# Optimization experiments

Measured on AMD Instinct MI355X. Metric: run time of the kernel, lower is better.

The kernel has to match this reference:

```python
"""One inference step of a hybrid diffusion / flow-matching backbone (DEPTH layers).

Every layer: sandwich RMSNorm + adaLN modulation around (1) a parallel-head-group
token-mixing sub-layer and (2) a dense SwiGLU channel mixer. The mixing width
(= D_MODEL) is split into four equal head groups, all reading one combined input
projection of the same normalised, modulated input:
  A chunked spatial-gating MLP (4 groups x 64 ch, 128x128 position mixing per group)
  B short gated convolution (256 ch, centred depthwise width-3 conv)
  C Fourier mixing (4 channel groups x 64 ch, Re 2-D DFT over positions x channels)
  D multi-head latent attention (4 heads, low-rank KV, decoupled 2-D axial rotary key)
Their outputs are concatenated and passed through one output projection.
Context tokens share the weights, are modulated by c_ctx, and read only context;
latent tokens read all latent tokens plus all context tokens (MLA only; the other
mixers treat context and latent as separate sequences).

Inputs:
  x_prompt    (BATCH, SEQ, D_MODEL)                  context tokens of new requests
  x_sample    (DEC_BATCH, DEC_SEQ, D_MODEL)          noisy latent tokens (grid width GRID_W)
  cache_ckv   (DEC_BATCH, DEPTH, PAST_LEN, KV_LORA)  cached normalised MLA KV latents of the context
  cache_krope (DEC_BATCH, DEPTH, PAST_LEN, QK_ROPE)  cached MLA decoupled keys of the context (no position)
  c           (DEC_BATCH, D_MODEL)                   conditioning vectors of the denoising requests
  c_ctx       (D_MODEL,)                             learned context modulation vector
  weights stacked over DEPTH (see setup_inputs).
Output tuple:
  (y_prompt    (BATCH, SEQ, D_MODEL),
   y_sample    (DEC_BATCH, DEC_SEQ, D_MODEL),
   state_ckv   (BATCH, DEPTH, SEQ, KV_LORA),
   state_krope (BATCH, DEPTH, SEQ, QK_ROPE))
"""
import jax, jax.numpy as jnp
from jax import lax

D_MODEL = 1024
BATCH = 32
SEQ = 256
DEPTH = 4
DEC_BATCH = 4
DEC_SEQ = 4096
PAST_LEN = 256

GRID_W = 64
MIX_WIDTH = D_MODEL
GROUP_W = MIX_WIDTH // 4
A_GROUPS = 4
A_CH = GROUP_W // A_GROUPS
CHUNK = 128
B_WIDTH = GROUP_W
CONV_WIDTH = 3
C_GROUPS = 4
C_CH = GROUP_W // C_GROUPS
MLA_HEADS = 4
QK_NOPE = 64
QK_ROPE = 32
V_DIM = 64
Q_LORA = 192
KV_LORA = 128
ROPE_BASE = 10000.0
AXIS_ROPE = QK_ROPE // 2
Q_BLOCK = 128
FF_HIDDEN = ((8 * D_MODEL // 3 + 255) // 256) * 256
EPS = 1e-6
P_A = 2 * GROUP_W
P_B = 3 * B_WIDTH
P_C = GROUP_W
P_D = Q_LORA + KV_LORA + QK_ROPE
P_TOTAL = P_A + P_B + P_C + P_D
SPLITS = [GROUP_W, 2 * GROUP_W, 2 * GROUP_W + B_WIDTH, 2 * GROUP_W + 2 * B_WIDTH,
          2 * GROUP_W + 3 * B_WIDTH, 2 * GROUP_W + 3 * B_WIDTH + P_C]


def rmsnorm(x, g):
    xf = x.astype(jnp.float32)
    y = xf * lax.rsqrt(jnp.mean(xf * xf, axis=-1, keepdims=True) + EPS)
    return (y * g.astype(jnp.float32)).astype(x.dtype)


def modulation(cond, w_ada, b_ada):
    m = jax.nn.silu(cond) @ w_ada + b_ada
    if cond.ndim == 2:
        m = m[:, None, :]
    return jnp.split(m, 6, axis=-1)


def rope_2d_tables(n):
    rows = n // GRID_W
    row = jnp.repeat(jnp.arange(rows, dtype=jnp.float32), GRID_W)
    col = jnp.tile(jnp.arange(GRID_W, dtype=jnp.float32), rows)
    inv = ROPE_BASE ** (-jnp.arange(0, AXIS_ROPE, 2, dtype=jnp.float32) / AXIS_ROPE)
    ang = jnp.stack([row[:, None] * inv, col[:, None] * inv], axis=1)
    return jnp.cos(ang), jnp.sin(ang)


def apply_rope_2d(x, cos, sin):
    xf = x.astype(jnp.float32)
    xr = xf.reshape(*x.shape[:-1], 2, 2, AXIS_ROPE // 2)
    x1, x2 = xr[..., 0, :], xr[..., 1, :]
    extra = x.ndim - 3
    c = cos.reshape(cos.shape[0], *([1] * extra), 2, AXIS_ROPE // 2)
    s = sin.reshape(sin.shape[0], *([1] * extra), 2, AXIS_ROPE // 2)
    out = jnp.stack([x1 * c - x2 * s, x2 * c + x1 * s], axis=-2)
    return out.reshape(x.shape).astype(x.dtype)


def chunk_mlp(u, v, spat_w, spat_b):
    b, n, _ = v.shape
    vr = v.reshape(b, n // CHUNK, CHUNK, A_GROUPS, A_CH)
    mixed = jnp.einsum('gpq,bnqgc->bnpgc', spat_w, vr) + spat_b.T[None, None, :, :, None]
    return u * mixed.reshape(b, n, GROUP_W)


def short_conv(h, gate_b, gate_c, conv_w, conv_b):
    z = gate_c * h
    zp = jnp.pad(z, ((0, 0), (1, 1), (0, 0)))
    y = zp[:, :-2] * conv_w[0] + zp[:, 1:-1] * conv_w[1] + zp[:, 2:] * conv_w[2] + conv_b
    return gate_b * y


def fourier_mix(x):
    b, n, _ = x.shape
    xg = x.astype(jnp.float32).reshape(b, n, C_GROUPS, C_CH)
    y = jnp.fft.fft2(xg, axes=(1, 3), norm='ortho').real
    return y.reshape(b, n, GROUP_W).astype(x.dtype)


def mla_project(pd, g_q_lora, w_uq, g_kv_lora):
    b, n, _ = pd.shape
    cq, ckv, k_rope = jnp.split(pd, [Q_LORA, Q_LORA + KV_LORA], axis=-1)
    q = (rmsnorm(cq, g_q_lora) @ w_uq).reshape(b, n, MLA_HEADS, QK_NOPE + QK_ROPE)
    q_nope, q_rope = q[..., :QK_NOPE], q[..., QK_NOPE:]
    return q_nope, q_rope, rmsnorm(ckv, g_kv_lora), k_rope


def mla_expand(ckv, w_ukv):
    b, n, _ = ckv.shape
    kv = (ckv @ w_ukv).reshape(b, n, MLA_HEADS, QK_NOPE + V_DIM)
    return kv[..., :QK_NOPE], kv[..., QK_NOPE:]


def mla_attend(q_nope, q_rope, k_nope, k_rope, v):
    b, n = q_nope.shape[:2]
    nb = n // Q_BLOCK
    qn_b = q_nope.reshape(b, nb, Q_BLOCK, MLA_HEADS, QK_NOPE).swapaxes(0, 1)
    qr_b = q_rope.reshape(b, nb, Q_BLOCK, MLA_HEADS, QK_ROPE).swapaxes(0, 1)
    scale = (QK_NOPE + QK_ROPE) ** -0.5

    def block(args):
        qn_i, qr_i = args
        s = (jnp.einsum('bqhd,bkhd->bhqk', qn_i, k_nope, preferred_element_type=jnp.float32)
             + jnp.einsum('bqhr,bkr->bhqk', qr_i, k_rope, preferred_element_type=jnp.float32))
        p = jax.nn.softmax(s * scale, axis=-1).astype(v.dtype)
        return jnp.einsum('bhqk,bkhd->bqhd', p, v)

    o = lax.map(block, (qn_b, qr_b))
    return o.swapaxes(0, 1).reshape(b, n, MLA_HEADS * V_DIM)


def swiglu(h, w_gate_up, w_down):
    g, u = jnp.split(h @ w_gate_up, 2, axis=-1)
    return (jax.nn.silu(g) * u) @ w_down


def trunk_layer(x, cond, ctx_ckv, ctx_krope, w_ada, b_ada, g_pre_mix, g_post_mix,
                g_pre_ffn, g_post_ffn, w_in, spat_w, spat_b, conv_w, conv_b,
                g_q_lora, w_uq, g_kv_lora, w_ukv, w_out, w_gate_up, w_down):
    shift1, scale1, gate1, shift2, scale2, gate2 = modulation(cond, w_ada, b_ada)
    h = rmsnorm(x, g_pre_mix) * (1.0 + scale1) + shift1
    pa_u, pa_v, pb_h, pb_b, pb_c, pc, pd = jnp.split(h @ w_in, SPLITS, axis=-1)
    y_a = chunk_mlp(pa_u, pa_v, spat_w, spat_b)
    y_b = short_conv(pb_h, pb_b, pb_c, conv_w, conv_b)
    y_c = fourier_mix(pc)
    q_nope, q_rope, ckv, k_rope = mla_project(pd, g_q_lora, w_uq, g_kv_lora)
    if ctx_ckv is None:
        k_nope, v = mla_expand(ckv, w_ukv)
        y_d = mla_attend(q_nope, q_rope, k_nope, k_rope, v)
    else:
        cos, sin = rope_2d_tables(x.shape[1])
        q_rope = apply_rope_2d(q_rope, cos, sin)
        k_rope = apply_rope_2d(k_rope, cos, sin)
        k_nope, v = mla_expand(jnp.concatenate([ckv, ctx_ckv], axis=1), w_ukv)
        k_rope_all = jnp.concatenate([k_rope, ctx_krope], axis=1)
        y_d = mla_attend(q_nope, q_rope, k_nope, k_rope_all, v)
    mix = jnp.concatenate([y_a, y_b, y_c, y_d], axis=-1) @ w_out
    x = x + gate1 * rmsnorm(mix, g_post_mix)
    h2 = rmsnorm(x, g_pre_ffn) * (1.0 + scale2) + shift2
    x = x + gate2 * rmsnorm(swiglu(h2, w_gate_up, w_down), g_post_ffn)
    return x, ckv, k_rope


def setup_inputs(seed: int = 0) -> dict:
    key = jax.random.key(seed)
    ks = jax.random.split(key, 24)

    def nrm(k, shape, s):
        return jax.random.normal(k, shape, jnp.float32) * s

    return {
        'x_prompt': nrm(ks[0], (BATCH, SEQ, D_MODEL), 1.0),
        'x_sample': nrm(ks[1], (DEC_BATCH, DEC_SEQ, D_MODEL), 1.0),
        'cache_ckv': nrm(ks[2], (DEC_BATCH, DEPTH, PAST_LEN, KV_LORA), 1.0),
        'cache_krope': nrm(ks[3], (DEC_BATCH, DEPTH, PAST_LEN, QK_ROPE), 1.0),
        'c': nrm(ks[4], (DEC_BATCH, D_MODEL), 1.0),
        'c_ctx': nrm(ks[5], (D_MODEL,), 1.0),
        'w_ada': nrm(ks[6], (DEPTH, D_MODEL, 6 * D_MODEL), 0.5 * D_MODEL ** -0.5),
        'b_ada': nrm(ks[7], (DEPTH, 6 * D_MODEL), 0.01),
        'g_pre_mix': 1.0 + nrm(ks[8], (DEPTH, D_MODEL), 0.01),
        'g_post_mix': 1.0 + nrm(ks[9], (DEPTH, D_MODEL), 0.01),
        'g_pre_ffn': 1.0 + nrm(ks[10], (DEPTH, D_MODEL), 0.01),
        'g_post_ffn': 1.0 + nrm(ks[11], (DEPTH, D_MODEL), 0.01),
        'w_in': nrm(ks[12], (DEPTH, D_MODEL, P_TOTAL), D_MODEL ** -0.5),
        'spat_w': nrm(ks[13], (DEPTH, A_GROUPS, CHUNK, CHUNK), CHUNK ** -0.5),
        'spat_b': 1.0 + nrm(ks[14], (DEPTH, A_GROUPS, CHUNK), 0.01),
        'conv_w': nrm(ks[15], (DEPTH, CONV_WIDTH, B_WIDTH), CONV_WIDTH ** -0.5),
        'conv_b': nrm(ks[16], (DEPTH, B_WIDTH), 0.01),
        'g_q_lora': 1.0 + nrm(ks[17], (DEPTH, Q_LORA), 0.01),
        'w_uq': nrm(ks[18], (DEPTH, Q_LORA, MLA_HEADS * (QK_NOPE + QK_ROPE)), Q_LORA ** -0.5),
        'g_kv_lora': 1.0 + nrm(ks[19], (DEPTH, KV_LORA), 0.01),
        'w_ukv': nrm(ks[20], (DEPTH, KV_LORA, MLA_HEADS * (QK_NOPE + V_DIM)), KV_LORA ** -0.5),
        'w_out': nrm(ks[21], (DEPTH, MIX_WIDTH, D_MODEL), MIX_WIDTH ** -0.5),
        'w_gate_up': nrm(ks[22], (DEPTH, D_MODEL, 2 * FF_HIDDEN), D_MODEL ** -0.5),
        'w_down': nrm(ks[23], (DEPTH, FF_HIDDEN, D_MODEL), FF_HIDDEN ** -0.5),
    }


def reference(x_prompt, x_sample, cache_ckv, cache_krope, c, c_ctx, w_ada, b_ada,
              g_pre_mix, g_post_mix, g_pre_ffn, g_post_ffn, w_in, spat_w, spat_b,
              conv_w, conv_b, g_q_lora, w_uq, g_kv_lora, w_ukv, w_out, w_gate_up, w_down):
    y_prompt = x_prompt
    y_sample = x_sample
    ckv_list = []
    krope_list = []
    for l in range(DEPTH):
        lp = (w_ada[l], b_ada[l], g_pre_mix[l], g_post_mix[l], g_pre_ffn[l], g_post_ffn[l],
              w_in[l], spat_w[l], spat_b[l], conv_w[l], conv_b[l], g_q_lora[l], w_uq[l],
              g_kv_lora[l], w_ukv[l], w_out[l], w_gate_up[l], w_down[l])
        y_prompt, ckv_l, krope_l = trunk_layer(y_prompt, c_ctx, None, None, *lp)
        ckv_list.append(ckv_l)
        krope_list.append(krope_l)
        y_sample, _, _ = trunk_layer(y_sample, c, cache_ckv[:, l], cache_krope[:, l], *lp)
    state_ckv = jnp.stack(ckv_list, axis=1)
    state_krope = jnp.stack(krope_list, axis=1)
    return (y_prompt, y_sample, state_ckv, state_krope)
```

## Files before the change

### kernel.hip

```cpp
#include <hip/hip_runtime.h>
#include <hip/hip_cooperative_groups.h>
#include <cstdio>
#include <cstdint>
namespace cg = cooperative_groups;
namespace pg8 {
#define PG8_LAS __attribute__((address_space(3)))
typedef unsigned short bf16_t;
typedef short bf16x8 __attribute__((ext_vector_type(8)));
typedef float f32x4 __attribute__((ext_vector_type(4)));
typedef unsigned u32x4 __attribute__((ext_vector_type(4)));
constexpr int BM = 256, BK = 64, HALF = 128, HTB = HALF * BK * 2  , STAGE_BYTES = 8 * HTB, NXCD = 8, WGM = 8;

__host__ __device__ __forceinline__ int lds_byte(int r, int c) { const int st = (r >> 4) * 2 + (c >> 5), rr = r & 15, cc = c & 31, ob = rr * 64 + cc * 2; return st * 1024 + (ob ^ (((ob >> 9) & 1) << 5)); }
__host__ __device__ __forceinline__ void stage_rc(int b, int& R, int& C) { const int st = b / 1024, sb = b % 1024, swz = sb ^ (((sb >> 9) & 1) << 5); R = (st >> 1) * 16 + swz / 64; C = (st & 1) * 32 + (swz % 64) / 2; }
__host__ __device__ __forceinline__ int perm32(int rho) { const int n = rho >> 4, i = rho & 15; return 8 * (i >> 2) + 4 * n + (i & 3); }

struct Unit { int pm, pn; int kh, nt, koff; };
struct Gemm { const bf16_t* A; const bf16_t* Bt; int M, N, K; };

struct StaticOrder {
    int nM, nN, nwg, G, c;
    __host__ __device__ void init(int M, int N, int G_, int c_) { nM = M / BM; nN = N / BM; nwg = nM * nN; G = G_; c = c_; }
    __host__ __device__ bool next(int i, Unit& u) const {
        const long L = (long)i * G + c; if (L >= nwg) return false;
// ... 410 lines not shown
constexpr int SPLIT_ROW0 = 16384;
__device__ __forceinline__ void load_T(const bf16_t* T, const bf16_t* T1, bool split, int r, int lane, f32x4 (&v)[4]) {
    load_row_bf16(T + (size_t)r * D, lane, v);
    if (split && r >= SPLIT_ROW0) { f32x4 w[4]; load_row_bf16(T1 + (size_t)r * D, lane, w);
#pragma unroll
        for (int j = 0; j < 4; ++j) v[j] = v[j] + w[j]; }
}
__device__ __forceinline__ void phase_norm0(const Ctx& C) {
    const int gw = C.bid * NWAVES + C.wave, NGW = C.G * NWAVES;
    bf16_t* H = (bf16_t*)(C.ws + WS_R1);
    f32x4 xn[4]; load_row_f32(xin_row(C, 0, gw), C.lane, xn);
    for (int r = gw; r < M; r += NGW) { f32x4 x[4];
#pragma unroll
        for (int j = 0; j < 4; ++j) x[j] = xn[j];
        if (r + NGW < M) load_row_f32(xin_row(C, 0, r + NGW), C.lane, xn);
        const int mi = mod_of_row(r);
        norm_mod_store(x, C.p.in[I_GPM], C.mod(0, mi, 1), C.mod(0, mi, 0), H + (size_t)r * D, C.lane); }
}
template <int which  > __device__ __forceinline__ void phase_post(const Ctx& C, int layer) {
    const int gw = C.bid * NWAVES + C.wave, NGW = C.G * NWAVES;
    const bf16_t* T = (const bf16_t*)(C.ws + (which == 0 ? WS_R2 : WS_MLA));
    const bf16_t* T1 = T + (size_t)M * D - (size_t)SPLIT_ROW0 * D;
    const bool split = (C.G == 256);
    bf16_t* H = (bf16_t*)(C.ws + WS_R1);
    const float* gpost = (which == 0 ? C.p.in[I_GPOM] : C.p.in[I_GPOF]) + layer * D;
    const bool do_next = (which == 0) || (layer + 1 < DEPTH);
    const int nl = which == 0 ? layer : layer + 1;
    const float* gnext = (which == 0 ? C.p.in[I_GPF] : C.p.in[I_GPM]) + (nl < DEPTH ? nl : 0) * D;
    f32x4 tn[4], xn[4];
    load_T(T, T1, split, gw, C.lane, tn); load_row_f32(which == 0 ? xin_row(C, layer, gw) : C.p.out + OUT_X + (size_t)gw * D, C.lane, xn);
    for (int r = gw; r < M; r += NGW) {
        const int mi = mod_of_row(r);
        f32x4 t[4], x[4];
#pragma unroll
        for (int j = 0; j < 4; ++j) { t[j] = tn[j]; x[j] = xn[j]; }
        if (r + NGW < M) { const int rn = r + NGW; load_T(T, T1, split, rn, C.lane, tn); load_row_f32(which == 0 ? xin_row(C, layer, rn) : C.p.out + OUT_X + (size_t)rn * D, C.lane, xn); }
        const float rs = row_rstd(t); const float* gate = C.mod(layer, mi, which == 0 ? 2 : 5);
        float* xo = C.p.out + OUT_X + (size_t)r * D;
#pragma unroll
        for (int j = 0; j < 4; ++j) { const int c = 4 * C.lane + 256 * j; const f32x4 gv = *(const f32x4*)(gpost + c), ga = *(const f32x4*)(gate + c);
            x[j] = x[j] + ga * (t[j] * rs * gv); *(f32x4*)(xo + c) = x[j]; }
        if (do_next) norm_mod_store(x, gnext, C.mod(nl, mi, which == 0 ? 4 : 1), C.mod(nl, mi, which == 0 ? 3 : 0), H + (size_t)r * D, C.lane);
    }
}

__device__ __forceinline__ void unit_chunk_mlp(const Ctx& C, int layer, int u) {
    const int chunk = u >> 2, g = u & 3, r0 = chunk * 128;
    const bf16_t* PROJ = (const bf16_t*)(C.ws + WS_R2); bf16_t* MIX = (bf16_t*)(C.ws + WS_R1);
    constexpr int VS = 136;
    LAS bf16_t* Vt = (LAS bf16_t*)C.lds;
    { const int q = C.tid >> 2, c0 = (C.tid & 3) * 16; const bf16_t* src = PROJ + (size_t)(r0 + q) * NP + PC_V + g * 64 + c0;
      const bf16x8 v0 = *(const bf16x8*)src, v1 = *(const bf16x8*)(src + 8);
#pragma unroll
      for (int j = 0; j < 8; ++j) { Vt[(c0 + j) * VS + q] = (bf16_t)v0[j]; Vt[(c0 + 8 + j) * VS + q] = (bf16_t)v1[j]; } }
    __syncthreads();
    const int l15 = C.lane & 15, hq = C.lane >> 4, w = C.wave;
    const bf16_t* Wg = (const bf16_t*)(C.wl(layer) + WL_SP) + (size_t)g * 128 * 128;
    bf16x8 bw[4];
#pragma unroll
    for (int ks = 0; ks < 4; ++ks) bw[ks] = *(const bf16x8*)(Wg + (size_t)(w * 16 + l15) * 128 + ks * 32 + 8 * hq);
    const int p = w * 16 + l15; const float bias = C.p.in[I_SPB][(layer * 4 + g) * 128 + p];
#pragma unroll
    for (int ct = 0; ct < 4; ++ct) {
        f32x4 acc = {0.f, 0.f, 0.f, 0.f};
#pragma unroll
        for (int ks = 0; ks < 4; ++ks) { const bf16x8 a = *(const LAS bf16x8*)(Vt + (ct * 16 + l15) * VS + ks * 32 + 8 * hq); acc = mma16(a, bw[ks], acc); }
        const int cc = g * 64 + ct * 16 + 4 * hq; const u32x2 uw = *(const u32x2*)(PROJ + (size_t)(r0 + p) * NP + PC_U + cc);
        f32x4 o; o[0] = bflo(uw.x) * (acc[0] + bias); o[1] = bfhi(uw.x) * (acc[1] + bias); o[2] = bflo(uw.y) * (acc[2] + bias); o[3] = bfhi(uw.y) * (acc[3] + bias);
        *(u32x2*)(MIX + (size_t)(r0 + p) * D + cc) = pk4(o);
    }
    __syncthreads();
}
__device__ __forceinline__ void unit_conv(const Ctx& C, int layer, int u) {
    const bf16_t* PROJ = (const bf16_t*)(C.ws + WS_R2); bf16_t* MIX = (bf16_t*)(C.ws + WS_R1);
    const float* cw = C.p.in[I_CVW] + layer * 3 * 256; const float* cb = C.p.in[I_CVB] + layer * 256;
    for (int it = 0; it < 8; ++it) {
        const int item = it * NTHREADS + C.tid, t = item >> 5, ch = (item & 31) * 8, r = u * 128 + t;
        const int pos = r < M_CTX ? (r & 255) : ((r - M_CTX) & 4095), len = r < M_CTX ? 256 : 4096;
        const bf16_t* base = PROJ + (size_t)r * NP;
        const bf16x8 h1 = *(const bf16x8*)(base + PC_H + ch), c1 = *(const bf16x8*)(base + PC_C + ch), gb = *(const bf16x8*)(base + PC_B + ch);
        bf16x8 h0 = h1, c0 = c1, h2 = h1, c2 = c1; const bool hasp = pos > 0, hasn = pos < len - 1;
        if (hasp) { h0 = *(const bf16x8*)(base - NP + PC_H + ch); c0 = *(const bf16x8*)(base - NP + PC_C + ch); }
        if (hasn) { h2 = *(const bf16x8*)(base + NP + PC_H + ch); c2 = *(const bf16x8*)(base + NP + PC_C + ch); }
        float o[8];
#pragma unroll
        for (int j = 0; j < 8; ++j) {
            const float z0 = hasp ? bf1((bf16_t)h0[j]) * bf1((bf16_t)c0[j]) : 0.f, z1 = bf1((bf16_t)h1[j]) * bf1((bf16_t)c1[j]), z2 = hasn ? bf1((bf16_t)h2[j]) * bf1((bf16_t)c2[j]) : 0.f;
            const float y = z0 * cw[ch + j] + z1 * cw[256 + ch + j] + z2 * cw[512 + ch + j] + cb[ch + j];
            o[j] = bf1((bf16_t)gb[j]) * y; }
        u32x4 w; w.x = pk2(o[0], o[1]); w.y = pk2(o[2], o[3]); w.z = pk2(o[4], o[5]); w.w = pk2(o[6], o[7]);
        *(u32x4*)(MIX + (size_t)r * D + 256 + ch) = w;
    }
}
__device__ __forceinline__ void unit_fourier_ctx(const Ctx& C, int u) {
    const int s = u >> 2, g = u & 3, l15 = C.lane & 15, hq = C.lane >> 4, w = C.wave;
    const bf16_t* PROJ = (const bf16_t*)(C.ws + WS_R2); bf16_t* MIX = (bf16_t*)(C.ws + WS_R1);
    const bf16_t* F64 = (const bf16_t*)(C.ws + WS_F64); const bf16_t* T256 = (const bf16_t*)(C.ws + WS_T256);
    constexpr int ZS = 520; LAS bf16_t* Zt = (LAS bf16_t*)C.lds;
#pragma unroll
    for (int i = 0; i < 2; ++i) { const int nt = 2 * w + i;
        bf16x8 a[2];
#pragma unroll
        for (int ks = 0; ks < 2; ++ks) a[ks] = *(const bf16x8*)(PROJ + (size_t)(s * 256 + nt * 16 + l15) * NP + PC_F + g * 64 + ks * 32 + 8 * hq);
#pragma unroll
        for (int mt = 0; mt < 8; ++mt) { f32x4 acc = {0.f, 0.f, 0.f, 0.f};
#pragma unroll
            for (int ks = 0; ks < 2; ++ks) { const bf16x8 b = *(const bf16x8*)(F64 + (size_t)(mt * 16 + l15) * 64 + ks * 32 + 8 * hq); acc = mma16(a[ks], b, acc); }
            const int mp = mt * 16 + l15;
            *(LAS u32x2*)(Zt + (mp & 63) * ZS + (mp >> 6) * 256 + nt * 16 + 4 * hq) = pk4(acc); } }
    __syncthreads();
#pragma unroll 1
    for (int i = 0; i < 2; ++i) { const int kt = 2 * w + i;
        f32x4 acc[4];
#pragma unroll
        for (int mt = 0; mt < 4; ++mt) acc[mt] = (f32x4){0.f, 0.f, 0.f, 0.f};
#pragma unroll 8
        for (int ks = 0; ks < 16; ++ks) { const bf16x8 b = *(const bf16x8*)(T256 + (size_t)(kt * 16 + l15) * 512 + ks * 32 + 8 * hq);
#pragma unroll
            for (int mt = 0; mt < 4; ++mt) { const bf16x8 a = *(const LAS bf16x8*)(Zt + (mt * 16 + l15) * ZS + ks * 32 + 8 * hq); acc[mt] = mma16(a, b, acc[mt]); } }
#pragma unroll
        for (int mt = 0; mt < 4; ++mt) *(u32x2*)(MIX + (size_t)(s * 256 + kt * 16 + l15) * D + 512 + g * 64 + mt * 16 + 4 * hq) = pk4(acc[mt] * (1.f / 128.f)); }
    __syncthreads();
}
__device__ __forceinline__ void unit_fourier_lat1(const Ctx& C, int u) {
    const int b = u >> 5, g = (u >> 3) & 3, nb = u & 7, l15 = C.lane & 15, hq = C.lane >> 4, n2 = nb * 8 + C.wave;
    const bf16_t* PROJ = (const bf16_t*)(C.ws + WS_R2);
    const bf16_t* F64 = (const bf16_t*)(C.ws + WS_F64); const bf16_t* T64R = (const bf16_t*)(C.ws + WS_T64R); const bf16_t* T64I = (const bf16_t*)(C.ws + WS_T64I);
    const f32x2* TW = (const f32x2*)(C.ws + WS_TW);
    bf16_t* GB = (bf16_t*)(C.ws + WS_GB) + (size_t)((b * 4 + g) * 64 + n2) * 64 * 128;
    constexpr int ZS = 136; LAS bf16_t* Zt = (LAS bf16_t*)(C.lds + C.wave * (64 * ZS * 2));
#pragma unroll 2
    for (int nt = 0; nt < 4; ++nt) {
        bf16x8 a[2];
#pragma unroll
        for (int ks = 0; ks < 2; ++ks) a[ks] = *(const bf16x8*)(PROJ + (size_t)(M_CTX + b * 4096 + (nt * 16 + l15) * 64 + n2) * NP + PC_F + g * 64 + ks * 32 + 8 * hq);
#pragma unroll
        for (int mt = 0; mt < 8; ++mt) { f32x4 acc = {0.f, 0.f, 0.f, 0.f};
#pragma unroll
            for (int ks = 0; ks < 2; ++ks) { const bf16x8 bb = *(const bf16x8*)(F64 + (size_t)(mt * 16 + l15) * 64 + ks * 32 + 8 * hq); acc = mma16(a[ks], bb, acc); }
            const int mp = mt * 16 + l15;
            *(LAS u32x2*)(Zt + (mp & 63) * ZS + (mp >> 6) * 64 + nt * 16 + 4 * hq) = pk4(acc); } }
    asm volatile("s_waitcnt lgkmcnt(0)" ::: "memory");
#pragma unroll 2
    for (int kt = 0; kt < 4; ++kt) {
        bf16x8 br[4], bi[4];
#pragma unroll
        for (int ks = 0; ks < 4; ++ks) { br[ks] = *(const bf16x8*)(T64R + (size_t)(kt * 16 + l15) * 128 + ks * 32 + 8 * hq); bi[ks] = *(const bf16x8*)(T64I + (size_t)(kt * 16 + l15) * 128 + ks * 32 + 8 * hq); }
        const int k1 = kt * 16 + l15; const f32x2 tw = TW[k1 * n2];
#pragma unroll
        for (int mt = 0; mt < 4; ++mt) { f32x4 ar = {0.f, 0.f, 0.f, 0.f}, ai = {0.f, 0.f, 0.f, 0.f};
#pragma unroll
            for (int ks = 0; ks < 4; ++ks) { const bf16x8 a = *(const LAS bf16x8*)(Zt + (mt * 16 + l15) * ZS + ks * 32 + 8 * hq); ar = mma16(a, br[ks], ar); ai = mma16(a, bi[ks], ai); }
            const f32x4 gr = ar * tw[0] + ai * tw[1], gi = ai * tw[0] - ar * tw[1];
            bf16_t* dst = GB + (size_t)k1 * 128 + mt * 16 + 4 * hq;
            *(u32x2*)dst = pk4(gr); *(u32x2*)(dst + 64) = pk4(gi); } }
    __syncthreads();
}
__device__ __forceinline__ void unit_fourier_lat2(const Ctx& C, int u) {
    const int b = u >> 5, g = (u >> 3) & 3, kb = u & 7, l15 = C.lane & 15, hq = C.lane >> 4, k1 = kb * 8 + C.wave;
    const bf16_t* T64B = (const bf16_t*)(C.ws + WS_T64B); bf16_t* MIX = (bf16_t*)(C.ws + WS_R1);
    const bf16_t* GB = (const bf16_t*)(C.ws + WS_GB) + (size_t)((b * 4 + g) * 64) * 64 * 128 + (size_t)k1 * 128;
    constexpr int ZS = 136; LAS bf16_t* Tt = (LAS bf16_t*)(C.lds + C.wave * (64 * ZS * 2));
#pragma unroll 4
    for (int it = 0; it < 16; ++it) { const int q = it * 64 + C.lane, n2 = q >> 4, cc = q & 15, part = cc >> 3, m0 = (cc & 7) * 8;
        const bf16x8 v = *(const bf16x8*)(GB + (size_t)n2 * 64 * 128 + cc * 8);
#pragma unroll
        for (int j = 0; j < 8; ++j) Tt[(m0 + j) * ZS + part * 64 + n2] = (bf16_t)v[j]; }
    asm volatile("s_waitcnt lgkmcnt(0)" ::: "memory");
#pragma unroll 2
    for (int kt = 0; kt < 4; ++kt) {
        bf16x8 bb[4];
#pragma unroll
        for (int ks = 0; ks < 4; ++ks) bb[ks] = *(const bf16x8*)(T64B + (size_t)(kt * 16 + l15) * 128 + ks * 32 + 8 * hq);
        const int k2 = kt * 16 + l15; const int row = M_CTX + b * 4096 + k1 + 64 * k2;
#pragma unroll
        for (int mt = 0; mt < 4; ++mt) { f32x4 acc = {0.f, 0.f, 0.f, 0.f};
#pragma unroll
            for (int ks = 0; ks < 4; ++ks) { const bf16x8 a = *(const LAS bf16x8*)(Tt + (mt * 16 + l15) * ZS + ks * 32 + 8 * hq); acc = mma16(a, bb[ks], acc); }
            *(u32x2*)(MIX + (size_t)row * D + 512 + g * 64 + mt * 16 + 4 * hq) = pk4(acc * (1.f / 512.f)); } }
    __syncthreads();
}
constexpr float QSCALE = 0.10206207261596577f * 1.4426950408889634f;
__device__ __forceinline__ void unit_mla_prep(const Ctx& C, int layer, int u) {
    const Params& p = C.p;
    const bf16_t* PROJ = (const bf16_t*)(C.ws + WS_R2);
    bf16_t* Q = (bf16_t*)(C.ws + WS_Q); bf16_t* KN = (bf16_t*)(C.ws + WS_KN); bf16_t* VT = (bf16_t*)(C.ws + WS_VT); bf16_t* KR = (bf16_t*)(C.ws + WS_KR);
    const f32x2* ROPE = (const f32x2*)(C.ws + WS_ROPE);
    constexpr int QS = 200, KS = 136;
    LAS bf16_t* CQ = (LAS bf16_t*)C.lds;
    LAS bf16_t* CK = (LAS bf16_t*)(C.lds + 128 * QS * 2);
    const bool is_tok = u < 192;
    int r0 = 0, keyrow0, keypos0, nk; size_t vtbase; bool lat;
    if (is_tok) { r0 = u * 128; lat = r0 >= M_CTX;
        if (!lat) { keyrow0 = r0; keypos0 = r0 & 255; nk = 256; vtbase = (size_t)(r0 & ~255) * 256; }
        else { const int b = (r0 - M_CTX) >> 12, n = (r0 - M_CTX) & 4095; keyrow0 = M_CTX + b * 4352 + n; keypos0 = n; nk = 4352; vtbase = (size_t)(M_CTX + b * 4352) * 256; } }
    else { const int cu = u - 192, b = cu >> 1, half = cu & 1; lat = true; keyrow0 = M_CTX + b * 4352 + 4096 + half * 128; keypos0 = 4096 + half * 128; nk = 4352; vtbase = (size_t)(M_CTX + b * 4352) * 256; }
    { const int t = C.tid >> 2, sub = C.tid & 3;
      if (is_tok) {
        const int r = r0 + t; const bf16_t* base = PROJ + (size_t)r * NP;
        float q[48], k[32]; float sq = 0.f, sk = 0.f;
#pragma unroll
        for (int i = 0; i < 6; ++i) { const bf16x8 v = *(const bf16x8*)(base + PC_Q + sub * 48 + i * 8);
#pragma unroll
            for (int j = 0; j < 8; ++j) { q[i * 8 + j] = bf1((bf16_t)v[j]); sq += q[i * 8 + j] * q[i * 8 + j]; } }
#pragma unroll
        for (int i = 0; i < 4; ++i) { const bf16x8 v = *(const bf16x8*)(base + PC_KV + sub * 32 + i * 8);
#pragma unroll
            for (int j = 0; j < 8; ++j) { k[i * 8 + j] = bf1((bf16_t)v[j]); sk += k[i * 8 + j] * k[i * 8 + j]; } }
        sq += __shfl_xor(sq, 1); sq += __shfl_xor(sq, 2); sk += __shfl_xor(sk, 1); sk += __shfl_xor(sk, 2);
        const float rq = 1.f / sqrtf(sq * (1.f / 192.f) + EPS), rk = 1.f / sqrtf(sk * (1.f / 128.f) + EPS);
        const float* gq = p.in[I_GQ] + layer * 192 + sub * 48; const float* gk = p.in[I_GKV] + layer * 128 + sub * 32;
#pragma unroll
        for (int i = 0; i < 6; ++i) { u32x4 w; w.x = pk2(q[i * 8 + 0] * rq * gq[i * 8 + 0], q[i * 8 + 1] * rq * gq[i * 8 + 1]); w.y = pk2(q[i * 8 + 2] * rq * gq[i * 8 + 2], q[i * 8 + 3] * rq * gq[i * 8 + 3]);
            w.z = pk2(q[i * 8 + 4] * rq * gq[i * 8 + 4], q[i * 8 + 5] * rq * gq[i * 8 + 5]); w.w = pk2(q[i * 8 + 6] * rq * gq[i * 8 + 6], q[i * 8 + 7] * rq * gq[i * 8 + 7]);
            *(LAS u32x4*)(CQ + t * QS + sub * 48 + i * 8) = w; }
        float* sckv = nullptr;
        if (!lat) { const int s = r >> 8, pos = r & 255; sckv = p.out + OUT_CKV + ((size_t)(s * 4 + layer) * 256 + pos) * 128 + sub * 32; }
#pragma unroll
        for (int i = 0; i < 4; ++i) { float o[8];
#pragma unroll
            for (int j = 0; j < 8; ++j) o[j] = k[i * 8 + j] * rk * gk[i * 8 + j];
            u32x4 w; w.x = pk2(o[0], o[1]); w.y = pk2(o[2], o[3]); w.z = pk2(o[4], o[5]); w.w = pk2(o[6], o[7]);
            *(LAS u32x4*)(CK + t * KS + sub * 32 + i * 8) = w;
            if (!lat) { *(f32x4*)(sckv + i * 8) = (f32x4){o[0], o[1], o[2], o[3]}; *(f32x4*)(sckv + i * 8 + 4) = (f32x4){o[4], o[5], o[6], o[7]}; } }
        { const bf16x8 v = *(const bf16x8*)(base + PC_KR + sub * 8); float x[8], o[8];
#pragma unroll
          for (int j = 0; j < 8; ++j) x[j] = bf1((bf16_t)v[j]);
          if (lat) { const int n = (r - M_CTX) & 4095; const int pos = (sub >> 1) == 0 ? (n >> 6) : (n & 63);
#pragma unroll
              for (int j = 0; j < 8; ++j) { const float pr = __shfl_xor(x[j], 1); const f32x2 cs = ROPE[pos * 8 + j]; o[j] = (sub & 1) == 0 ? x[j] * cs[0] - pr * cs[1] : x[j] * cs[0] + pr * cs[1]; } }
          else {
#pragma unroll
              for (int j = 0; j < 8; ++j) o[j] = x[j];
              const int s = r >> 8, pos = r & 255; float* skr = p.out + OUT_KR + ((size_t)(s * 4 + layer) * 256 + pos) * 32 + sub * 8;
              *(f32x4*)skr = (f32x4){o[0], o[1], o[2], o[3]}; *(f32x4*)(skr + 4) = (f32x4){o[4], o[5], o[6], o[7]}; }
          u32x4 w; w.x = pk2(o[0], o[1]); w.y = pk2(o[2], o[3]); w.z = pk2(o[4], o[5]); w.w = pk2(o[6], o[7]);
          *(u32x4*)(KR + (size_t)(keyrow0 + t) * 32 + sub * 8) = w; }
      } else {
        const int cu = u - 192, b = cu >> 1, half = cu & 1, row = half * 128 + t;
        const float* src = p.in[I_CCKV] + ((size_t)(b * 4 + layer) * 256 + row) * 128 + sub * 32;
#pragma unroll
        for (int i = 0; i < 4; ++i) { const f32x4 v0 = *(const f32x4*)(src + i * 8), v1 = *(const f32x4*)(src + i * 8 + 4);
            u32x4 w; w.x = pk2(v0[0], v0[1]); w.y = pk2(v0[2], v0[3]); w.z = pk2(v1[0], v1[1]); w.w = pk2(v1[2], v1[3]);
            *(LAS u32x4*)(CK + t * KS + sub * 32 + i * 8) = w; }
        const float* ksrc = p.in[I_CKR] + ((size_t)(b * 4 + layer) * 256 + row) * 32 + sub * 8;
        const f32x4 v0 = *(const f32x4*)ksrc, v1 = *(const f32x4*)(ksrc + 4);
        u32x4 w; w.x = pk2(v0[0], v0[1]); w.y = pk2(v0[2], v0[3]); w.z = pk2(v1[0], v1[1]); w.w = pk2(v1[2], v1[3]);
        *(u32x4*)(KR + (size_t)(keyrow0 + t) * 32 + sub * 8) = w;
      } }
    __syncthreads();
    const int l15 = C.lane & 15, hq = C.lane >> 4, w = C.wave;
    if (is_tok) {
        const bf16_t* Wq = (const bf16_t*)(C.wl(layer) + WL_UQ);
        bf16x8 aq[3][6];
#pragma unroll
        for (int j = 0; j < 3; ++j)
#pragma unroll
            for (int ks = 0; ks < 6; ++ks) aq[j][ks] = *(const bf16x8*)(Wq + (size_t)((3 * w + j) * 16 + l15) * 192 + ks * 32 + 8 * hq);
#pragma unroll 2
        for (int tt = 0; tt < 8; ++tt) {
            bf16x8 bq[6];
#pragma unroll
            for (int ks = 0; ks < 6; ++ks) bq[ks] = *(const LAS bf16x8*)(CQ + (tt * 16 + l15) * QS + ks * 32 + 8 * hq);
            const int r = r0 + tt * 16 + l15; const int n = (r - M_CTX) & 4095;
#pragma unroll
            for (int j = 0; j < 3; ++j) { const int nt = 3 * w + j; f32x4 acc = {0.f, 0.f, 0.f, 0.f};
#pragma unroll
                for (int ks = 0; ks < 6; ++ks) acc = mma16(aq[j][ks], bq[ks], acc);
                const int sub6 = nt % 6;
                if (lat && sub6 >= 4) { const int pos = sub6 == 4 ? (n >> 6) : (n & 63);
#pragma unroll
                    for (int jj = 0; jj < 4; ++jj) { const float pr = __shfl_xor(acc[jj], 32); const f32x2 cs = ROPE[pos * 8 + ((4 * hq + jj) & 7)]; acc[jj] = hq < 2 ? acc[jj] * cs[0] - pr * cs[1] : acc[jj] * cs[0] + pr * cs[1]; } }
                *(u32x2*)(Q + (size_t)r * 384 + nt * 16 + 4 * hq) = pk4(acc * QSCALE); }
        }
    }
    { const bf16_t* Wkv = (const bf16_t*)(C.wl(layer) + WL_UKV);
      bf16x8 wf[4][4];
#pragma unroll
      for (int j = 0; j < 4; ++j)
#pragma unroll
          for (int ks = 0; ks < 4; ++ks) wf[j][ks] = *(const bf16x8*)(Wkv + (size_t)((4 * w + j) * 16 + l15) * 128 + ks * 32 + 8 * hq);
      const int h = w >> 1; const bool isv = (w & 1) != 0;
#pragma unroll 2
      for (int tt = 0; tt < 8; ++tt) {
          bf16x8 ck[4];
#pragma unroll
          for (int ks = 0; ks < 4; ++ks) ck[ks] = *(const LAS bf16x8*)(CK + (tt * 16 + l15) * KS + ks * 32 + 8 * hq);
#pragma unroll
          for (int j = 0; j < 4; ++j) { f32x4 acc = {0.f, 0.f, 0.f, 0.f};
              if (!isv) {
#pragma unroll
                  for (int ks = 0; ks < 4; ++ks) acc = mma16(wf[j][ks], ck[ks], acc);
                  *(u32x2*)(KN + (size_t)(keyrow0 + tt * 16 + l15) * 256 + h * 64 + j * 16 + 4 * hq) = pk4(acc);
              } else {
#pragma unroll
                  for (int ks = 0; ks < 4; ++ks) acc = mma16(ck[ks], wf[j][ks], acc);
                  *(u32x2*)(VT + vtbase + (size_t)(h * 64 + j * 16 + l15) * nk + keypos0 + tt * 16 + 4 * hq) = pk4(acc);
              } } } }
    __syncthreads();
}

constexpr int AKS = 104, AVS = 72;
constexpr int ABUF = 64 * AKS * 2 + 64 * AVS * 2;
__device__ __forceinline__ void unit_attention(const Ctx& C, int u) {
    int rowbase, keyrow0, nk, h; size_t vtbase;
    if (u < 128) { const int s = u >> 2; h = u & 3; rowbase = s * 256; keyrow0 = s * 256; nk = 256; vtbase = (size_t)(s * 256) * 256; }
    else { const int v0 = u - 128; const int v = (C.G == 256) ? (((v0 & 7) * 2 + (v0 >> 7)) << 4) | ((v0 >> 3) & 15) : v0;
           const int b = v >> 6, qb = v & 15; h = (v >> 4) & 3; rowbase = M_CTX + b * 4096 + qb * 256; keyrow0 = M_CTX + b * 4352; nk = 4352; vtbase = (size_t)keyrow0 * 256; }
    const bf16_t* Q = (const bf16_t*)(C.ws + WS_Q); const bf16_t* KN = (const bf16_t*)(C.ws + WS_KN); const bf16_t* VT = (const bf16_t*)(C.ws + WS_VT); const bf16_t* KR = (const bf16_t*)(C.ws + WS_KR);
    bf16_t* MIX = (bf16_t*)(C.ws + WS_R1);
    const int l31 = C.lane & 31, hh = C.lane >> 5; const int qrow = rowbase + C.wave * 32 + l31;
    bf16x8 qf[6];
#pragma unroll
    for (int ks = 0; ks < 6; ++ks) qf[ks] = *(const bf16x8*)(Q + (size_t)qrow * 384 + h * 96 + ks * 16 + 8 * hh);
    f32x16 o0, o1;
#pragma unroll
    for (int i = 0; i < 16; ++i) { o0[i] = 0.f; o1[i] = 0.f; }
    float mrun = -1e30f, lsum = 0.f;
    const int skey = C.tid >> 3, sc8 = (C.tid & 7) * 8, rkey = (C.tid & 255) >> 2, rc8 = (C.tid & 3) * 8;
    const bf16_t* gkn = KN + (size_t)(keyrow0 + skey) * 256 + h * 64 + sc8;
    const bf16_t* gkr = KR + (size_t)(keyrow0 + rkey) * 32 + rc8;
    const bf16_t* gvt = VT + vtbase + (size_t)(h * 64 + skey) * nk + sc8;
    const bool do_r = C.tid < 256;
    const int lkn = (skey * AKS + sc8) * 2, lkr = (rkey * AKS + 64 + rc8) * 2, lvt = 64 * AKS * 2 + (skey * AVS + sc8) * 2;
    const int ntile = nk >> 6;
    u32x4 rk = *(const u32x4*)gkn, rr = do_r ? *(const u32x4*)gkr : (u32x4){0u, 0u, 0u, 0u}, rv = *(const u32x4*)gvt;
    *(LAS u32x4*)(C.lds + lkn) = rk; if (do_r) *(LAS u32x4*)(C.lds + lkr) = rr; *(LAS u32x4*)(C.lds + lvt) = rv;
    __syncthreads();
#pragma unroll 1
    for (int kt = 0; kt < ntile; ++kt) {
        const bool more = kt + 1 < ntile;
        if (more) { rk = *(const u32x4*)(gkn + (size_t)(kt + 1) * 64 * 256); if (do_r) rr = *(const u32x4*)(gkr + (size_t)(kt + 1) * 64 * 32); rv = *(const u32x4*)(gvt + (kt + 1) * 64); }
        LAS unsigned char* B = C.lds + (kt & 1) * ABUF;
        const LAS bf16_t* Kl = (const LAS bf16_t*)B; const LAS bf16_t* Vl = (const LAS bf16_t*)(B + 64 * AKS * 2);
        bf16x8 ka[2][6];
#pragma unroll
        for (int ks = 0; ks < 6; ++ks) { ka[0][ks] = *(const LAS bf16x8*)(Kl + l31 * AKS + ks * 16 + 8 * hh); ka[1][ks] = *(const LAS bf16x8*)(Kl + (32 + l31) * AKS + ks * 16 + 8 * hh); }
        __builtin_amdgcn_sched_barrier(0);
        f32x16 s0, s1;
#pragma unroll
        for (int i = 0; i < 16; ++i) { s0[i] = 0.f; s1[i] = 0.f; }
#pragma unroll
        for (int ks = 0; ks < 6; ++ks) { s0 = mma32(ka[0][ks], qf[ks], s0); s1 = mma32(ka[1][ks], qf[ks], s1); }
        __builtin_amdgcn_sched_barrier(0);
        u32x2 vr[2][2][4];
#pragma unroll
        for (int t = 0; t < 2; ++t)
#pragma unroll
            for (int ss = 0; ss < 2; ++ss) { const int ko = 32 * t + 16 * ss + 4 * hh;
                vr[t][ss][0] = *(const LAS u32x2*)(Vl + l31 * AVS + ko); vr[t][ss][1] = *(const LAS u32x2*)(Vl + l31 * AVS + ko + 8);
                vr[t][ss][2] = *(const LAS u32x2*)(Vl + (32 + l31) * AVS + ko); vr[t][ss][3] = *(const LAS u32x2*)(Vl + (32 + l31) * AVS + ko + 8); }
        __builtin_amdgcn_sched_barrier(0);
        float mx = fmaxf(s0[0], s1[0]);
#pragma unroll
        for (int i = 1; i < 16; ++i) mx = fmaxf(mx, fmaxf(s0[i], s1[i]));
        mx = fmaxf(mx, __shfl_xor(mx, 32));
        if (__builtin_amdgcn_ballot_w64(mx > mrun + 8.f) != 0ull) { const float mnew = fmaxf(mrun, mx); const float alpha = __builtin_amdgcn_exp2f(mrun - mnew); lsum *= alpha; o0 = o0 * alpha; o1 = o1 * alpha; mrun = mnew; }
        float ps = 0.f;
#pragma unroll
        for (int i = 0; i < 16; ++i) { s0[i] = __builtin_amdgcn_exp2f(s0[i] - mrun); s1[i] = __builtin_amdgcn_exp2f(s1[i] - mrun); ps += s0[i] + s1[i]; }
        lsum += ps;
#pragma unroll
        for (int t = 0; t < 2; ++t)
#pragma unroll
            for (int ss = 0; ss < 2; ++ss) {
                u32x4 w;
                if (t == 0) { w.x = pk2(s0[8 * ss + 0], s0[8 * ss + 1]); w.y = pk2(s0[8 * ss + 2], s0[8 * ss + 3]); w.z = pk2(s0[8 * ss + 4], s0[8 * ss + 5]); w.w = pk2(s0[8 * ss + 6], s0[8 * ss + 7]); }
                else { w.x = pk2(s1[8 * ss + 0], s1[8 * ss + 1]); w.y = pk2(s1[8 * ss + 2], s1[8 * ss + 3]); w.z = pk2(s1[8 * ss + 4], s1[8 * ss + 5]); w.w = pk2(s1[8 * ss + 6], s1[8 * ss + 7]); }
                const bf16x8 pf = __builtin_bit_cast(bf16x8, w);
                const bf16x8 va = __builtin_bit_cast(bf16x8, (u32x4){vr[t][ss][0].x, vr[t][ss][0].y, vr[t][ss][1].x, vr[t][ss][1].y}), vb = __builtin_bit_cast(bf16x8, (u32x4){vr[t][ss][2].x, vr[t][ss][2].y, vr[t][ss][3].x, vr[t][ss][3].y});
                o0 = mma32(va, pf, o0); o1 = mma32(vb, pf, o1);
            }
        if (more) { LAS unsigned char* Bn = C.lds + ((kt + 1) & 1) * ABUF; *(LAS u32x4*)(Bn + lkn) = rk; if (do_r) *(LAS u32x4*)(Bn + lkr) = rr; *(LAS u32x4*)(Bn + lvt) = rv; }
        __syncthreads();
    }
    lsum += __shfl_xor(lsum, 32);
    const float inv = 1.f / lsum;
    bf16_t* orow = MIX + (size_t)qrow * D + 768 + h * 64;
#pragma unroll
    for (int i = 0; i < 4; ++i) { const int dv = 8 * i + 4 * hh;
        *(u32x2*)(orow + dv) = pk4((f32x4){o0[4 * i] * inv, o0[4 * i + 1] * inv, o0[4 * i + 2] * inv, o0[4 * i + 3] * inv});
        *(u32x2*)(orow + 32 + dv) = pk4((f32x4){o1[4 * i] * inv, o1[4 * i + 1] * inv, o1[4 * i + 2] * inv, o1[4 * i + 3] * inv}); }
}

#define XB_TMO      128
#define XB_XCNT(j)  (256  + 64 * (j))
#define XB_XSUB(j)  (1280 + 64 * (j))
#define XB_XGEN(j)  (2304 + 64 * (j))
#define XB_TOP      3328
#define XB_TOPGEN   3392
#define XCD_BAR_WORDS 3456
#define XB_SPIN_CAP (1u << 18)

__device__ __forceinline__ unsigned xb_ld(unsigned* p)              { return __hip_atomic_load(p, __ATOMIC_RELAXED, __HIP_MEMORY_SCOPE_AGENT); }
__device__ __forceinline__ unsigned xb_add(unsigned* p, unsigned v) { return __hip_atomic_fetch_add(p, v, __ATOMIC_RELAXED, __HIP_MEMORY_SCOPE_AGENT); }
__device__ __forceinline__ unsigned xb_xcc_id() { return (unsigned)__builtin_amdgcn_s_getreg((3 << 11) | 20) & 0xFu; }
#define XB_SPIN(cond, bar) do { unsigned _sp = 0; while (cond) { __builtin_amdgcn_s_sleep(1); \
    if ((++_sp & 255u) == 0u) { if (xb_ld(&(bar)[XB_TMO])) break; if (_sp > XB_SPIN_CAP) { atomicAdd(&(bar)[XB_TMO], 1u); break; } } } } while (0)

struct XcdBarrier {
    unsigned* bar; unsigned x;
    volatile LAS unsigned* st;
};

__device__ __forceinline__ XcdBarrier xcd_barrier_post(unsigned* bar, volatile LAS unsigned* st) {
    XcdBarrier b; b.bar = bar; b.x = xb_xcc_id(); b.st = st;
    if (threadIdx.x == 0) (void)xb_add(&bar[XB_XCNT(b.x)], 1u);
    return b;
}
__device__ __forceinline__ void xcd_barrier_complete(unsigned* bar, unsigned x, unsigned& nloc, unsigned& nx) {
    const unsigned G = gridDim.x * gridDim.y * gridDim.z;
    unsigned sum, cnt, mine, sp = 0u;
    for (;;) {
        sum = 0u; cnt = 0u; mine = 0u;
#pragma unroll
        for (unsigned j = 0; j < 16; ++j) { const unsigned c = xb_ld(&bar[XB_XCNT(j)]); sum += c; cnt += (c > 0u) ? 1u : 0u; mine = (j == x) ? c : mine; }
        if (sum == G) break;
        __builtin_amdgcn_s_sleep(1);
        if ((++sp & 255u) == 0u) { if (xb_ld(&bar[XB_TMO])) break; if (sp > XB_SPIN_CAP) { atomicAdd(&bar[XB_TMO], 1u); break; } }
    }
    nloc = mine > 0u ? mine : 1u; nx = cnt > 0u ? cnt : 1u;
}

__device__ __forceinline__ void xcd_barrier(const XcdBarrier& b) {
    asm volatile("s_waitcnt vmcnt(0)" ::: "memory");
    __syncthreads();
    if (threadIdx.x == 0) {
        unsigned* bar = b.bar;
        __builtin_amdgcn_s_waitcnt(0);
        unsigned nloc = b.st[0], nx = b.st[1];
        if (nloc == 0u) { xcd_barrier_complete(bar, b.x, nloc, nx); b.st[0] = nloc; b.st[1] = nx; }
        const unsigned old = xb_add(&bar[XB_XSUB(b.x)], 1u);
        const unsigned gen = old / nloc;
        if (old + 1u == (gen + 1u) * nloc) {
            __builtin_amdgcn_fence(__ATOMIC_RELEASE, "agent");
            asm volatile("s_waitcnt vmcnt(0)" ::: "memory");
            const unsigned og = xb_add(&bar[XB_TOP], 1u);
            const unsigned tg = og / nx;
            if (og + 1u == (tg + 1u) * nx) xb_add(&bar[XB_TOPGEN], 1u);
            else XB_SPIN(xb_ld(&bar[XB_TOPGEN]) == tg, bar);
            __builtin_amdgcn_fence(__ATOMIC_ACQUIRE, "agent");
            xb_add(&bar[XB_XGEN(b.x)], 1u);
            asm volatile("s_waitcnt vmcnt(0)" ::: "memory");
        } else {
            XB_SPIN(xb_ld(&bar[XB_XGEN(b.x)]) == gen, bar);
            __builtin_amdgcn_fence(__ATOMIC_ACQUIRE, "agent");
            asm volatile("s_waitcnt vmcnt(0)" ::: "memory");
        }
    }
    __syncthreads();
}

__global__ void __launch_bounds__(NTHREADS, 2) mk_fwd(Params p) {
    extern __shared__ __attribute__((aligned(16))) unsigned char lds_raw[];
    cg::grid_group grid = cg::this_grid();
    Ctx C; C.p = p; C.lds = (LAS unsigned char*)lds_raw; C.tid = threadIdx.x; C.lane = C.tid & 63; C.wave = __builtin_amdgcn_readfirstlane(C.tid >> 6); C.bid = blockIdx.x; C.G = gridDim.x; C.ws = p.ws;

    volatile LAS unsigned* bst = (volatile LAS unsigned*)(C.lds + LDS_BYTES - 64);
    if (threadIdx.x < 2) bst[threadIdx.x] = 0u;
    __syncthreads();
    const XcdBarrier bar = xcd_barrier_post((unsigned*)(p.ws + WS_BAR), bst);
    C.refresh(); phase_prologue(C);
    grid.sync();
    C.refresh(); phase_norm0(C);
    xcd_barrier(bar);
#pragma unroll 1
    for (int layer = 0; layer < DEPTH; ++layer) {
        { C.refresh(); bf16_t* R1 = (bf16_t*)(C.ws + WS_R1); bf16_t* R2 = (bf16_t*)(C.ws + WS_R2); unsigned char* wl = C.wl(layer); pg8::Gemm g{R1, (const bf16_t*)(wl + WL_IN), M, NPP, D}; pg8::StaticOrder S; S.init(M, NPP, C.G, C.bid); pg8::EpiStore E{R2, NP, NP};
          pg8::gemm_phase<pg8::EpiStore, pg8::StaticOrder, true, true>(C.lds, g, S, E); }
        xcd_barrier(bar);
        C.refresh();
        for (int u = C.bid; u < 768 + 192 + 128 + 128 + 200; u += C.G) {
            C.refresh();
            if (u < 768) unit_chunk_mlp(C, layer, u);
            else if (u < 960) unit_conv(C, layer, u - 768);
            else if (u < 1088) unit_fourier_ctx(C, u - 960);
            else if (u < 1216) unit_fourier_lat1(C, u - 1088);
            else unit_mla_prep(C, layer, u - 1216);
        }
        xcd_barrier(bar);
        C.refresh();
        for (int u = C.bid; u < 512; u += C.G) {
            C.refresh();
            if (u < 256) unit_attention(C, 128 + u);
            else if (u < 384) unit_attention(C, u - 256);
            else unit_fourier_lat2(C, u - 384);
        }
        xcd_barrier(bar);
        { C.refresh(); bf16_t* R1 = (bf16_t*)(C.ws + WS_R1); bf16_t* R2 = (bf16_t*)(C.ws + WS_R2); unsigned char* wl = C.wl(layer); pg8::Gemm g{R1, (const bf16_t*)(wl + WL_OUT), M, D, D}; pg8::SplitTailOrder S; S.init(D, C.G, C.bid); pg8::EpiStoreSplit E{R2, R2 + (size_t)M * D - (size_t)SPLIT_ROW0 * D, D};
          pg8::gemm_phase<pg8::EpiStoreSplit, pg8::SplitTailOrder, true, true>(C.lds, g, S, E); }
        xcd_barrier(bar);
        C.refresh(); phase_post<0>(C, layer);
        xcd_barrier(bar);
        { C.refresh(); bf16_t* R1 = (bf16_t*)(C.ws + WS_R1); bf16_t* R2 = (bf16_t*)(C.ws + WS_R2); unsigned char* wl = C.wl(layer); pg8::Gemm g{R1, (const bf16_t*)(wl + WL_GU), M, 2 * FF, D}; pg8::StaticOrder S; S.init(M, 2 * FF, C.G, C.bid); pg8::EpiSwiGLU E{R2, FF};
          pg8::gemm_phase<pg8::EpiSwiGLU, pg8::StaticOrder, true, true>(C.lds, g, S, E);
          if (C.G == 256 && layer + 1 < DEPTH && C.bid >= 64) { C.refresh(); transpose_items(C, (layer + 1) * TI_L + (C.bid - 64), 192, (layer + 2) * TI_L); } }
        xcd_barrier(bar);
        { C.refresh(); bf16_t* R2 = (bf16_t*)(C.ws + WS_R2); bf16_t* R3 = (bf16_t*)(C.ws + WS_MLA); unsigned char* wl = C.wl(layer); pg8::Gemm g{R2, (const bf16_t*)(wl + WL_DN), M, D, FF}; pg8::SplitTailOrder S; S.init(FF, C.G, C.bid); pg8::EpiStoreSplit E{R3, R3 + (size_t)M * D - (size_t)SPLIT_ROW0 * D, D};
          pg8::gemm_phase<pg8::EpiStoreSplit, pg8::SplitTailOrder, true, true>(C.lds, g, S, E); }
        xcd_barrier(bar);
        C.refresh(); phase_post<1>(C, layer);
        if (layer + 1 < DEPTH) xcd_barrier(bar);
    }
}

extern "C" void kernel_launch(void* const* d_in, const int* in_sizes, int n_in, void* d_out, int out_size, void* d_ws, size_t ws_size, hipStream_t stream) {
    static int grid = 0;
    if (grid == 0) {
        if (n_in != 24 || ws_size < WS_END) { fprintf(stderr, "kernel_launch: need 24 inputs and %zu bytes of workspace; got %d, %zu\n", (size_t)WS_END, n_in, ws_size); grid = -1; return; }
        int dev = 0, cus = 0, per_cu = 0;
        if (hipGetDevice(&dev) != hipSuccess || hipDeviceGetAttribute(&cus, hipDeviceAttributeMultiprocessorCount, dev) != hipSuccess) { grid = -1; return; }
        if (hipFuncSetAttribute((const void*)mk_fwd, hipFuncAttributeMaxDynamicSharedMemorySize, LDS_BYTES) != hipSuccess) { fprintf(stderr, "kernel_launch: hipFuncSetAttribute failed\n"); grid = -1; return; }
        if (hipOccupancyMaxActiveBlocksPerMultiprocessor(&per_cu, (const void*)mk_fwd, NTHREADS, LDS_BYTES) != hipSuccess || per_cu < 1) fprintf(stderr, "kernel_launch: occupancy query says %d blocks per CU\n", per_cu);
        (void)hipGetLastError();
        grid = cus;
    }
    if (grid < 0) return;
    Params p{};
    for (int i = 0; i < 24; ++i) p.in[i] = (const float*)d_in[i];
    p.out = (float*)d_out; p.ws = (unsigned char*)d_ws;
    if (hipMemsetAsync((char*)d_ws + WS_BAR, 0, WS_BAR_BYTES, stream) != hipSuccess) { fprintf(stderr, "kernel_launch: memset failed\n"); return; }
    void* args[] = {&p};
    hipError_t e = hipLaunchCooperativeKernel((const void*)mk_fwd, dim3(grid), dim3(NTHREADS), args, LDS_BYTES, stream);
    if (e != hipSuccess) fprintf(stderr, "kernel_launch: cooperative launch failed: %s (grid %d)\n", hipGetErrorString(e), grid);
}
```

Baseline: 3.652 ms.

## Restructure attention softmax: fold max into MMA init, integer max, MMA row-sum

Rewrites the online-softmax inner loop of the attention unit. The running max is subtracted by seeding the QK MMA accumulator with a negative-max vector. The per-tile max check uses integer max3 on the float bit patterns against a fixed rescale threshold. The row sum comes from an extra MMA of a ones operand against the probability fragment instead of scalar VALU additions. This aims to cut VALU and exp-argument work per key tile, at the cost of one more MFMA per sub-block and 32 more accumulator registers.

```diff
diff --git a/kernel.hip b/kernel.hip
--- a/kernel.hip
+++ b/kernel.hip
@@ -736,6 +736,7 @@
 
 constexpr int AKS = 104, AVS = 72;
 constexpr int ABUF = 64 * AKS * 2 + 64 * AVS * 2;
+__device__ __forceinline__ int imax3(int a, int b, int c) { return max(a, max(b, c)); }
 __device__ __forceinline__ void unit_attention(const Ctx& C, int u) {
     int rowbase, keyrow0, nk, h; size_t vtbase;
     if (u < 128) { const int s = u >> 2; h = u & 3; rowbase = s * 256; keyrow0 = s * 256; nk = 256; vtbase = (size_t)(s * 256) * 256; }
@@ -747,10 +748,11 @@
     bf16x8 qf[6];
 #pragma unroll
     for (int ks = 0; ks < 6; ++ks) qf[ks] = *(const bf16x8*)(Q + (size_t)qrow * 384 + h * 96 + ks * 16 + 8 * hh);
-    f32x16 o0, o1;
-#pragma unroll
-    for (int i = 0; i < 16; ++i) { o0[i] = 0.f; o1[i] = 0.f; }
-    float mrun = -1e30f, lsum = 0.f;
+    f32x16 o0, o1, o2, negm;
+#pragma unroll
+    for (int i = 0; i < 16; ++i) { o0[i] = 0.f; o1[i] = 0.f; o2[i] = 0.f; negm[i] = 0.f; }
+    const unsigned onew = (l31 == 0) ? 0x3F803F80u : 0u;
+    const bf16x8 onesf = __builtin_bit_cast(bf16x8, (u32x4){onew, onew, onew, onew});
     const int skey = C.tid >> 3, sc8 = (C.tid & 7) * 8, rkey = (C.tid & 255) >> 2, rc8 = (C.tid & 3) * 8;
     const bf16_t* gkn = KN + (size_t)(keyrow0 + skey) * 256 + h * 64 + sc8;
     const bf16_t* gkr = KR + (size_t)(keyrow0 + rkey) * 32 + rc8;
@@ -771,11 +773,9 @@
 #pragma unroll
         for (int ks = 0; ks < 6; ++ks) { ka[0][ks] = *(const LAS bf16x8*)(Kl + l31 * AKS + ks * 16 + 8 * hh); ka[1][ks] = *(const LAS bf16x8*)(Kl + (32 + l31) * AKS + ks * 16 + 8 * hh); }
         __builtin_amdgcn_sched_barrier(0);
-        f32x16 s0, s1;
-#pragma unroll
-        for (int i = 0; i < 16; ++i) { s0[i] = 0.f; s1[i] = 0.f; }
-#pragma unroll
-        for (int ks = 0; ks < 6; ++ks) { s0 = mma32(ka[0][ks], qf[ks], s0); s1 = mma32(ka[1][ks], qf[ks], s1); }
+        f32x16 s0 = mma32(ka[0][0], qf[0], negm), s1 = mma32(ka[1][0], qf[0], negm);
+#pragma unroll
+        for (int ks = 1; ks < 6; ++ks) { s0 = mma32(ka[0][ks], qf[ks], s0); s1 = mma32(ka[1][ks], qf[ks], s1); }
         __builtin_amdgcn_sched_barrier(0);
         u32x2 vr[2][2][4];
 #pragma unroll
@@ -785,15 +785,31 @@
                 vr[t][ss][0] = *(const LAS u32x2*)(Vl + l31 * AVS + ko); vr[t][ss][1] = *(const LAS u32x2*)(Vl + l31 * AVS + ko + 8);
                 vr[t][ss][2] = *(const LAS u32x2*)(Vl + (32 + l31) * AVS + ko); vr[t][ss][3] = *(const LAS u32x2*)(Vl + (32 + l31) * AVS + ko + 8); }
         __builtin_amdgcn_sched_barrier(0);
-        float mx = fmaxf(s0[0], s1[0]);
-#pragma unroll
-        for (int i = 1; i < 16; ++i) mx = fmaxf(mx, fmaxf(s0[i], s1[i]));
-        mx = fmaxf(mx, __shfl_xor(mx, 32));
-        if (__builtin_amdgcn_ballot_w64(mx > mrun + 8.f) != 0ull) { const float mnew = fmaxf(mrun, mx); const float alpha = __builtin_amdgcn_exp2f(mrun - mnew); lsum *= alpha; o0 = o0 * alpha; o1 = o1 * alpha; mrun = mnew; }
-        float ps = 0.f;
-#pragma unroll
-        for (int i = 0; i < 16; ++i) { s0[i] = __builtin_amdgcn_exp2f(s0[i] - mrun); s1[i] = __builtin_amdgcn_exp2f(s1[i] - mrun); ps += s0[i] + s1[i]; }
-        lsum += ps;
+        float d; bool resc;
+        if (kt == 0) {
+            float mx = fmaxf(s0[0], s1[0]);
+#pragma unroll
+            for (int i = 1; i < 16; ++i) mx = fmaxf(mx, fmaxf(s0[i], s1[i]));
+            d = fmaxf(mx, __shfl_xor(mx, 32)); resc = true;
+        } else {
+            int im = imax3(__builtin_bit_cast(int, s0[0]), __builtin_bit_cast(int, s1[0]), __builtin_bit_cast(int, s0[1]));
+            im = imax3(im, __builtin_bit_cast(int, s1[1]), __builtin_bit_cast(int, s0[2])); im = imax3(im, __builtin_bit_cast(int, s1[2]), __builtin_bit_cast(int, s0[3]));
+            im = imax3(im, __builtin_bit_cast(int, s1[3]), __builtin_bit_cast(int, s0[4])); im = imax3(im, __builtin_bit_cast(int, s1[4]), __builtin_bit_cast(int, s0[5]));
+            im = imax3(im, __builtin_bit_cast(int, s1[5]), __builtin_bit_cast(int, s0[6])); im = imax3(im, __builtin_bit_cast(int, s1[6]), __builtin_bit_cast(int, s0[7]));
+            im = imax3(im, __builtin_bit_cast(int, s1[7]), __builtin_bit_cast(int, s0[8])); im = imax3(im, __builtin_bit_cast(int, s1[8]), __builtin_bit_cast(int, s0[9]));
+            im = imax3(im, __builtin_bit_cast(int, s1[9]), __builtin_bit_cast(int, s0[10])); im = imax3(im, __builtin_bit_cast(int, s1[10]), __builtin_bit_cast(int, s0[11]));
+            im = imax3(im, __builtin_bit_cast(int, s1[11]), __builtin_bit_cast(int, s0[12])); im = imax3(im, __builtin_bit_cast(int, s1[12]), __builtin_bit_cast(int, s0[13]));
+            im = imax3(im, __builtin_bit_cast(int, s1[13]), __builtin_bit_cast(int, s0[14])); im = imax3(im, __builtin_bit_cast(int, s1[14]), __builtin_bit_cast(int, s0[15]));
+            im = max(im, __builtin_bit_cast(int, s1[15]));
+            im = max(im, __shfl_xor(im, 32));
+            resc = __builtin_amdgcn_ballot_w64(im > 0x41000000) != 0ull; d = im > 0x41000000 ? __builtin_bit_cast(float, im) : 0.f;
+        }
+        if (resc) {
+            if (kt != 0) { const float alpha = __builtin_amdgcn_exp2f(-d); o0 = o0 * alpha; o1 = o1 * alpha; o2 = o2 * alpha; }
+            negm = negm - d; s0 = s0 - d; s1 = s1 - d;
+        }
+#pragma unroll
+        for (int i = 0; i < 16; ++i) { s0[i] = __builtin_amdgcn_exp2f(s0[i]); s1[i] = __builtin_amdgcn_exp2f(s1[i]); }
 #pragma unroll
         for (int t = 0; t < 2; ++t)
 #pragma unroll
@@ -803,12 +819,12 @@
                 else { w.x = pk2(s1[8 * ss + 0], s1[8 * ss + 1]); w.y = pk2(s1[8 * ss + 2], s1[8 * ss + 3]); w.z = pk2(s1[8 * ss + 4], s1[8 * ss + 5]); w.w = pk2(s1[8 * ss + 6], s1[8 * ss + 7]); }
                 const bf16x8 pf = __builtin_bit_cast(bf16x8, w);
                 const bf16x8 va = __builtin_bit_cast(bf16x8, (u32x4){vr[t][ss][0].x, vr[t][ss][0].y, vr[t][ss][1].x, vr[t][ss][1].y}), vb = __builtin_bit_cast(bf16x8, (u32x4){vr[t][ss][2].x, vr[t][ss][2].y, vr[t][ss][3].x, vr[t][ss][3].y});
-                o0 = mma32(va, pf, o0); o1 = mma32(vb, pf, o1);
+                o0 = mma32(va, pf, o0); o1 = mma32(vb, pf, o1); o2 = mma32(onesf, pf, o2);
             }
         if (more) { LAS unsigned char* Bn = C.lds + ((kt + 1) & 1) * ABUF; *(LAS u32x4*)(Bn + lkn) = rk; if (do_r) *(LAS u32x4*)(Bn + lkr) = rr; *(LAS u32x4*)(Bn + lvt) = rv; }
         __syncthreads();
     }
-    lsum += __shfl_xor(lsum, 32);
+    const float lsum = o2[0] + __shfl_xor(o2[0], 32);
     const float inv = 1.f / lsum;
     bf16_t* orow = MIX + (size_t)qrow * D + 768 + h * 64;
 #pragma unroll
```

New measurement: 3.643 ms. Within noise of the previous version (-0.2%).
